# Kernel optimization log

Measured on AMD Instinct MI355X. Metric: run time of the kernel, lower is better.

Reference implementation:

```python
import jax, jax.numpy as jnp
from jax import lax
import numpy as np

D_MODEL = 1024
BATCH = 2
SEQ = 8192
DEPTH = 1
DEC_BATCH = 128
DEC_SEQ = 8
PAST_LEN = 2048
PAGE_SIZE = 128

D_MIX = D_MODEL
HG_HEADS = 8
HG_DK = 64
HG_DV = 64
HG_QK = HG_HEADS * HG_DK
HG_WIDTH = HG_HEADS * HG_DV
HG_CHUNK = 64
SB_HEADS = 8
SB_DH = 64
SB_WIDTH = SB_HEADS * SB_DH
SB_QBLOCK = 128
SB_SCALE = SB_DH ** -0.5
SB_BIAS_INIT = -7.0
N_MEM = 256
CA_HEADS = 4
CA_DH = D_MODEL // CA_HEADS
D_FF = 2816
CONV_W = 3
RMS_EPS = 1e-6
D_IN = 2 * HG_QK + 2 * HG_WIDTH + 3 * SB_WIDTH


def rmsnorm(x, g):
    xf = x.astype(jnp.float32)
    y = xf * lax.rsqrt(jnp.mean(xf * xf, axis=-1, keepdims=True) + RMS_EPS)
    return (y * g.astype(jnp.float32)).astype(x.dtype)


def hgrn2_recurrence(q, logf, k, v, s0, chunk):
    n, t, h, dk = q.shape
    dv = v.shape[-1]
    nc = t // chunk

    def to_chunks(a):
        return a.reshape(n, nc, chunk, h, a.shape[-1]).transpose(1, 0, 2, 3, 4)

    causal = jnp.tril(jnp.ones((chunk, chunk), dtype=bool))[None, :, :, None, None]

    def step(s, inp):
        qc, lfc, kc, vc = inp
        b = jnp.cumsum(lfc, axis=1)
        o_inter = jnp.einsum('nthk,nhkv->nthv', qc * jnp.exp(b), s)
        diff = jnp.where(causal, b[:, :, None] - b[:, None, :], 0.0)
        decay = jnp.where(causal, jnp.exp(diff), 0.0)
        att = jnp.einsum('nthk,ntshk,nshk->nhts', qc, decay, kc)
        o_intra = jnp.einsum('nhts,nshv->nthv', att, vc)
        b_last = b[:, -1]
        s_new = jnp.exp(b_last)[..., None] * s + jnp.einsum(
            'nshk,nshv->nhkv', kc * jnp.exp(b_last[:, None] - b), vc)
        return s_new, o_inter + o_intra

    s_t, o = lax.scan(step, s0, (to_chunks(q), to_chunks(logf), to_chunks(k), to_chunks(v)))
    return o.transpose(1, 0, 2, 3, 4).reshape(n, t, h, dv), s_t


def sb_attend(q, k, v, bias, q_pos, k_pos):
    z = jnp.einsum('nqhd,nkhd->nhqk', q.astype(jnp.float32), k.astype(jnp.float32)) * SB_SCALE
    z = z + bias.astype(jnp.float32)[None, :, None, None]
    strict = (k_pos[None, :] < q_pos[:, None])[None, None]
    c = jnp.where(strict, jax.nn.log_sigmoid(-z), 0.0)
    later = lax.cumsum(c, axis=3, reverse=True) - c
    a = jnp.where(strict, jnp.exp(jax.nn.log_sigmoid(z) + later), 0.0)
    return jnp.einsum('nhqk,nkhd->nqhd', a, v.astype(jnp.float32))


def stick_breaking(q, k, v, bias, q_offset):
    n, t, h, d = q.shape
    qb = min(SB_QBLOCK, t)
    nb = t // qb
    k_pos = jnp.arange(k.shape[1])

    def one_block(i):
        q_blk = lax.dynamic_slice_in_dim(q, i * qb, qb, axis=1)
        q_pos = q_offset + i * qb + jnp.arange(qb)
        return sb_attend(q_blk, k, v, bias, q_pos, k_pos)

    o = lax.map(one_block, jnp.arange(nb))
    return o.transpose(1, 0, 2, 3, 4).reshape(n, t, h, d)


def token_mix(h, p, lb, s0, past_k, past_v, chunk):
    n, t, _ = h.shape
    f32 = jnp.float32
    proj = h @ p['w_in']
    sizes = [HG_QK, HG_QK, HG_WIDTH, HG_WIDTH, SB_WIDTH, SB_WIDTH, SB_WIDTH]
    cuts = [int(c) for c in np.cumsum(sizes)[:-1]]
    hq, hf, hi, hgate, sq, sk, sv = jnp.split(proj, cuts, axis=-1)
    q = hq.reshape(n, t, HG_HEADS, HG_DK).astype(f32)
    f = lb + (1.0 - lb) * jax.nn.sigmoid(hf.reshape(n, t, HG_HEADS, HG_DK).astype(f32))
    vin = hi.reshape(n, t, HG_HEADS, HG_DV).astype(f32)
    o_hg, s_t = hgrn2_recurrence(q, jnp.log(f), 1.0 - f, vin, s0.astype(f32), chunk)
    o_hg = o_hg * lax.rsqrt(jnp.mean(o_hg * o_hg, axis=-1, keepdims=True) + RMS_EPS)
    o_hg = o_hg.reshape(n, t, HG_WIDTH) * p['hg_norm'].astype(f32) * jax.nn.silu(hgate.astype(f32))
    qs = sq.reshape(n, t, SB_HEADS, SB_DH)
    ks = sk.reshape(n, t, SB_HEADS, SB_DH)
    vs = sv.reshape(n, t, SB_HEADS, SB_DH)
    if past_k is None:
        keys, vals, offset = ks, vs, 0
    else:
        keys = jnp.concatenate([past_k.astype(ks.dtype), ks], axis=1)
        vals = jnp.concatenate([past_v.astype(vs.dtype), vs], axis=1)
        offset = past_k.shape[1]
    o_sb = stick_breaking(qs, keys, vals, p['sb_bias'], offset).reshape(n, t, SB_WIDTH)
    mixed = jnp.concatenate([o_hg, o_sb], axis=-1).astype(h.dtype) @ p['w_o']
    return mixed, s_t, ks, vs


def cross_attend(h, mk, mv, p):
    n, t, _ = h.shape
    q = (h @ p['w_cq']).reshape(n, t, CA_HEADS, CA_DH)
    s = jnp.einsum('nthd,nmhd->nhtm', q.astype(jnp.float32), mk.astype(jnp.float32)) * (CA_DH ** -0.5)
    pr = jax.nn.softmax(s, axis=-1)
    o = jnp.einsum('nhtm,nmhd->nthd', pr, mv.astype(jnp.float32))
    return o.reshape(n, t, CA_HEADS * CA_DH).astype(h.dtype) @ p['w_co']


def conv_ffn(h, p, buf):
    t = h.shape[1]
    u = h @ p['w_up']
    ext = jnp.concatenate([buf.astype(u.dtype), u], axis=1)
    c = p['conv_b'] + sum(p['conv_w'][j] * ext[:, j:j + t] for j in range(CONV_W))
    gate, val = jnp.split(c, 2, axis=-1)
    y = (jax.nn.gelu(gate, approximate=True) * val) @ p['w_down']
    return y, ext[:, t:]


def layer_forward(x, p, lb, s0, past_k, past_v, buf, mk, mv, chunk):
    mixed, s_t, k_new, v_new = token_mix(rmsnorm(x, p['g_mix_pre']), p, lb, s0, past_k, past_v, chunk)
    x = x + rmsnorm(mixed, p['g_mix_post'])
    x = x + rmsnorm(cross_attend(rmsnorm(x, p['g_ca_pre']), mk, mv, p), p['g_ca_post'])
    y, buf_new = conv_ffn(rmsnorm(x, p['g_ffn_pre']), p, buf)
    x = x + rmsnorm(y, p['g_ffn_post'])
    return x, s_t, k_new, v_new, buf_new


def memory_kv(mem, g, w_ck, w_cv):
    n = mem.shape[0]
    mn = rmsnorm(mem, g)
    mk = (mn @ w_ck).reshape(n, N_MEM, CA_HEADS, CA_DH)
    mv = (mn @ w_cv).reshape(n, N_MEM, CA_HEADS, CA_DH)
    return mk, mv


def setup_inputs(seed: int = 0) -> dict:
    key = jax.random.key(seed)
    ks = jax.random.split(key, 32)
    f32 = jnp.float32

    def nrm(k, shape, scale):
        return jax.random.normal(k, shape, f32) * scale

    def gain(k, shape):
        return 1.0 + 0.1 * jax.random.normal(k, shape, f32)

    n_pages = PAST_LEN // PAGE_SIZE
    n_pool = (DEC_BATCH * n_pages * 5) // 4
    perm = jax.random.permutation(ks[0], n_pool)
    page_table = perm[:DEC_BATCH * n_pages].reshape(DEC_BATCH, n_pages).astype(jnp.int32)
    return {
        'x_prompt': nrm(ks[1], (BATCH, SEQ, D_MODEL), 1.0),
        'x_sample': nrm(ks[2], (DEC_BATCH, DEC_SEQ, D_MODEL), 1.0),
        'cache_sb_k': nrm(ks[3], (DEPTH, n_pool, PAGE_SIZE, SB_HEADS, SB_DH), 1.0),
        'cache_sb_v': nrm(ks[4], (DEPTH, n_pool, PAGE_SIZE, SB_HEADS, SB_DH), 1.0),
        'state_hgrn': nrm(ks[5], (DEPTH, DEC_BATCH, HG_HEADS, HG_DK, HG_DV), 0.5),
        'state_ffn_conv': nrm(ks[6], (DEPTH, DEC_BATCH, CONV_W - 1, 2 * D_FF), 1.0),
        'cache_mem_k': nrm(ks[7], (DEPTH, DEC_BATCH, N_MEM, CA_HEADS, CA_DH), 1.0),
        'cache_mem_v': nrm(ks[8], (DEPTH, DEC_BATCH, N_MEM, CA_HEADS, CA_DH), 1.0),
        'page_table': page_table,
        'mem_prompt': nrm(ks[9], (BATCH, N_MEM, D_MODEL), 1.0),
        'w_in': nrm(ks[10], (DEPTH, D_MODEL, D_IN), D_MODEL ** -0.5),
        'hg_norm': gain(ks[11], (DEPTH, HG_WIDTH)),
        'hg_lb': nrm(ks[12], (DEPTH + 1, HG_QK), 0.5),
        'sb_bias': SB_BIAS_INIT + nrm(ks[29], (DEPTH, SB_HEADS), 0.5),
        'w_o': nrm(ks[13], (DEPTH, D_MIX, D_MODEL), D_MIX ** -0.5),
        'g_mix_pre': gain(ks[14], (DEPTH, D_MODEL)),
        'g_mix_post': gain(ks[15], (DEPTH, D_MODEL)),
        'g_ca_pre': gain(ks[16], (DEPTH, D_MODEL)),
        'g_ca_post': gain(ks[17], (DEPTH, D_MODEL)),
        'g_mem': gain(ks[18], (DEPTH, D_MODEL)),
        'w_cq': nrm(ks[19], (DEPTH, D_MODEL, D_MODEL), D_MODEL ** -0.5),
        'w_ck': nrm(ks[20], (DEPTH, D_MODEL, D_MODEL), D_MODEL ** -0.5),
        'w_cv': nrm(ks[21], (DEPTH, D_MODEL, D_MODEL), D_MODEL ** -0.5),
        'w_co': nrm(ks[22], (DEPTH, D_MODEL, D_MODEL), D_MODEL ** -0.5),
        'g_ffn_pre': gain(ks[23], (DEPTH, D_MODEL)),
        'g_ffn_post': gain(ks[24], (DEPTH, D_MODEL)),
        'w_up': nrm(ks[25], (DEPTH, D_MODEL, 2 * D_FF), D_MODEL ** -0.5),
        'conv_w': nrm(ks[26], (DEPTH, CONV_W, 2 * D_FF), CONV_W ** -0.5),
        'conv_b': nrm(ks[27], (DEPTH, 2 * D_FF), 0.01),
        'w_down': nrm(ks[28], (DEPTH, D_FF, D_MODEL), D_FF ** -0.5),
    }


def reference(x_prompt, x_sample, cache_sb_k, cache_sb_v, state_hgrn, state_ffn_conv,
              cache_mem_k, cache_mem_v, page_table, mem_prompt,
              w_in, hg_norm, hg_lb, sb_bias, w_o, g_mix_pre, g_mix_post, g_ca_pre, g_ca_post, g_mem,
              w_cq, w_ck, w_cv, w_co, g_ffn_pre, g_ffn_post, w_up, conv_w, conv_b, w_down):
    n_prompt, seq_len, _ = x_prompt.shape
    n_dec, dec_len, _ = x_sample.shape
    n_pages = page_table.shape[1]
    past_len = n_pages * PAGE_SIZE
    lower_bounds = jnp.cumsum(jax.nn.softmax(hg_lb.astype(jnp.float32), axis=0), axis=0)

    yp, ys = x_prompt, x_sample
    kp_l, vp_l, sp_l, bp_l, mkp_l, mvp_l = [], [], [], [], [], []
    ks_l, vs_l, ss_l, bs_l = [], [], [], []
    for l in range(DEPTH):
        p = {'w_in': w_in[l], 'hg_norm': hg_norm[l], 'sb_bias': sb_bias[l], 'w_o': w_o[l],
             'g_mix_pre': g_mix_pre[l], 'g_mix_post': g_mix_post[l],
             'g_ca_pre': g_ca_pre[l], 'g_ca_post': g_ca_post[l],
             'w_cq': w_cq[l], 'w_co': w_co[l],
             'g_ffn_pre': g_ffn_pre[l], 'g_ffn_post': g_ffn_post[l],
             'w_up': w_up[l], 'conv_w': conv_w[l], 'conv_b': conv_b[l], 'w_down': w_down[l]}
        lb = lower_bounds[l].reshape(HG_HEADS, HG_DK)

        mk_p, mv_p = memory_kv(mem_prompt, g_mem[l], w_ck[l], w_cv[l])
        s0_p = jnp.zeros((n_prompt, HG_HEADS, HG_DK, HG_DV), jnp.float32)
        buf_p = jnp.zeros((n_prompt, CONV_W - 1, 2 * D_FF), x_prompt.dtype)
        yp, s_p, k_p, v_p, nb_p = layer_forward(yp, p, lb, s0_p, None, None, buf_p,
                                                mk_p, mv_p, min(HG_CHUNK, seq_len))

        past_k = cache_sb_k[l][page_table].reshape(n_dec, past_len, SB_HEADS, SB_DH)
        past_v = cache_sb_v[l][page_table].reshape(n_dec, past_len, SB_HEADS, SB_DH)
        ys, s_s, k_s, v_s, nb_s = layer_forward(ys, p, lb, state_hgrn[l], past_k, past_v,
                                                state_ffn_conv[l], cache_mem_k[l], cache_mem_v[l],
                                                dec_len)

        kp_l.append(k_p); vp_l.append(v_p); sp_l.append(s_p); bp_l.append(nb_p)
        mkp_l.append(mk_p); mvp_l.append(mv_p)
        ks_l.append(k_s); vs_l.append(v_s); ss_l.append(s_s); bs_l.append(nb_s)

    return (yp, ys,
            jnp.stack(kp_l), jnp.stack(vp_l), jnp.stack(sp_l), jnp.stack(bp_l),
            jnp.stack(mkp_l), jnp.stack(mvp_l),
            jnp.stack(ks_l), jnp.stack(vs_l), jnp.stack(ss_l), jnp.stack(bs_l))
```

## Files before the change

### kernel.hip

```cpp
#include <hip/hip_runtime.h>
#include <cstdio>
#include <cstdint>
namespace pg8 {
#define PG8_LAS __attribute__((address_space(3)))
typedef unsigned short bf16_t;
typedef short bf16x8 __attribute__((ext_vector_type(8)));
typedef float f32x4 __attribute__((ext_vector_type(4)));
typedef unsigned u32x4 __attribute__((ext_vector_type(4)));
constexpr int BM = 256, BK = 64, HALF = 128, HTB = HALF * BK * 2  , STAGE_BYTES = 8 * HTB, NXCD = 8, WGM = 8;

__host__ __device__ __forceinline__ int lds_byte(int r, int c) { const int st = (r >> 4) * 2 + (c >> 5), rr = r & 15, cc = c & 31, ob = rr * 64 + cc * 2; return st * 1024 + (ob ^ (((ob >> 9) & 1) << 5)); }
__host__ __device__ __forceinline__ void stage_rc(int b, int& R, int& C) { const int st = b / 1024, sb = b % 1024, swz = sb ^ (((sb >> 9) & 1) << 5); R = (st >> 1) * 16 + swz / 64; C = (st & 1) * 32 + (swz % 64) / 2; }
__host__ __device__ __forceinline__ int perm32(int rho) { const int n = rho >> 4, i = rho & 15; return 8 * (i >> 2) + 4 * n + (i & 3); }

struct Unit { int pm, pn; };
struct Gemm { const bf16_t* A; const bf16_t* Bt; int M, N, K; };

struct StaticOrder {
    int nM, nN, nwg, G, c;
    __host__ __device__ void init(int M, int N, int G_, int c_) { nM = M / BM; nN = N / BM; nwg = nM * nN; G = G_; c = c_; }
    __host__ __device__ bool next(int i, Unit& u) const {
        const long L = (long)i * G + c; if (L >= nwg) return false;
        int wgid = (int)L; { const int q = nwg / NXCD, r = nwg % NXCD, xcd = wgid % NXCD, off = wgid / NXCD; wgid = (xcd < r ? xcd * (q + 1) : r * (q + 1) + (xcd - r) * q) + off; }
        const int nig = WGM * nN, gid = wgid / nig, fm = gid * WGM, gsz = (nM - fm) < WGM ? (nM - fm) : WGM;
// ... 245 lines not shown

struct XcdBarrier {
    unsigned* bar; unsigned x;
    volatile LAS unsigned* st;
};

__device__ __forceinline__ XcdBarrier xcd_barrier_post(unsigned* bar, volatile LAS unsigned* st) {
    XcdBarrier b; b.bar = bar; b.x = xb_xcc_id(); b.st = st;
    if (threadIdx.x == 0) (void)xb_add(&bar[XB_XCNT(b.x)], 1u);
    return b;
}
__device__ __forceinline__ void xcd_barrier_complete(unsigned* bar, unsigned x, unsigned& nloc, unsigned& nx) {
    const unsigned G = gridDim.x * gridDim.y * gridDim.z;
    unsigned sum, cnt, mine, sp = 0u;
    for (;;) {
        sum = 0u; cnt = 0u; mine = 0u;
#pragma unroll
        for (unsigned j = 0; j < 16; ++j) { const unsigned c = xb_ld(&bar[XB_XCNT(j)]); sum += c; cnt += (c > 0u) ? 1u : 0u; mine = (j == x) ? c : mine; }
        if (sum == G) break;
        __builtin_amdgcn_s_sleep(1);
        if ((++sp & 255u) == 0u) { if (xb_ld(&bar[XB_TMO])) break; if (sp > XB_SPIN_CAP) { atomicAdd(&bar[XB_TMO], 1u); break; } }
    }
    nloc = mine > 0u ? mine : 1u; nx = cnt > 0u ? cnt : 1u;
}

__device__ __forceinline__ void xcd_barrier(const XcdBarrier& b) {
    asm volatile("s_waitcnt vmcnt(0)" ::: "memory");
    __syncthreads();
    if (threadIdx.x == 0) {
        unsigned* bar = b.bar;
        __builtin_amdgcn_s_waitcnt(0);
        unsigned nloc = b.st[0], nx = b.st[1];
        if (nloc == 0u) { xcd_barrier_complete(bar, b.x, nloc, nx); b.st[0] = nloc; b.st[1] = nx; }
        const unsigned old = xb_add(&bar[XB_XSUB(b.x)], 1u);
        const unsigned gen = old / nloc;
        if (old + 1u == (gen + 1u) * nloc) {
            __builtin_amdgcn_fence(__ATOMIC_RELEASE, "agent");
            asm volatile("s_waitcnt vmcnt(0)" ::: "memory");
            const unsigned og = xb_add(&bar[XB_TOP], 1u);
            const unsigned tg = og / nx;
            if (og + 1u == (tg + 1u) * nx) xb_add(&bar[XB_TOPGEN], 1u);
            else XB_SPIN(xb_ld(&bar[XB_TOPGEN]) == tg, bar);
            __builtin_amdgcn_fence(__ATOMIC_ACQUIRE, "agent");
            xb_add(&bar[XB_XGEN(b.x)], 1u);
            asm volatile("s_waitcnt vmcnt(0)" ::: "memory");
        } else {
            XB_SPIN(xb_ld(&bar[XB_XGEN(b.x)]) == gen, bar);
            __builtin_amdgcn_fence(__ATOMIC_ACQUIRE, "agent");
            asm volatile("s_waitcnt vmcnt(0)" ::: "memory");
        }
    }
    __syncthreads();
}
constexpr int NWAVES = 8, NTHREADS = 512;
constexpr int DM = 1024, SEQ = 8192, NBATCH = 2, MP = NBATCH * SEQ, NDEC = 128, TDEC = 8, MS = NDEC * TDEC, MT = MP + MS;
constexpr int DIN = 3584, HW = 512, NH = 8, HD = 64;
constexpr int NMEM = 256, CAH = 4, CAD = 256, DFF = 2816, DFF2 = 5632;
constexpr int PAST = 2048, PAGE = 128, NPAGES = 16;
constexpr float RMS_EPS = 1e-6f, LOG2E = 1.4426950408889634f;
constexpr float SQ_SCALE = 0.125f * LOG2E;
constexpr float CQ_SCALE = 0.0625f * LOG2E;
enum { I_XP = 0, I_XS, I_CK, I_CV, I_SH, I_SC, I_MK, I_MV, I_PT, I_MEM, I_WIN, I_HGN, I_HLB, I_SBB, I_WO, I_GMIXPRE, I_GMIXPOST, I_GCAPRE, I_GCAPOST, I_GMEM,
       I_WCQ, I_WCK, I_WCV, I_WCO, I_GFFNPRE, I_GFFNPOST, I_WUP, I_CONVW, I_CONVB, I_WDN, N_IN };
constexpr size_t O_YP = 0, O_YS = 16777216, O_KP = 17825792, O_VP = 26214400, O_HP = 34603008, O_CP = 34668544, O_MKP = 34691072, O_MVP = 35215360,
                 O_KS = 35739648, O_VS = 36263936, O_HS = 36788224, O_CS = 40982528, O_END = 42424320;
constexpr size_t MiB = 1u << 20;
constexpr size_t WS_CTL = 0, CTL_ZERO_BYTES = 1 * MiB;
constexpr size_t WS_WIN = 2 * MiB, WS_WO = 9 * MiB, WS_WCQ = 11 * MiB, WS_WCO = 13 * MiB, WS_WCKV = 15 * MiB, WS_WUP = 19 * MiB, WS_WDN = 30 * MiB;
constexpr size_t WS_LB = 36 * MiB, WS_MN = 37 * MiB, WS_MK = 38 * MiB, WS_MV = 39 * MiB;
constexpr size_t WS_H = 40 * MiB, WS_QH = 74 * MiB, WS_LF = 91 * MiB, WS_VH = 125 * MiB, WS_GH = 142 * MiB, WS_SQ = 159 * MiB, WS_SK = 176 * MiB, WS_SV = 193 * MiB;
constexpr size_t WS_OMIX = 210 * MiB, WS_BR = 244 * MiB, WS_X1 = 278 * MiB, WS_X2 = 346 * MiB, WS_QCA = 414 * MiB, WS_U = 448 * MiB, WS_G = 635 * MiB, WS_UCT = 730 * MiB, WS_DC = 762 * MiB, WS_SCT = 763 * MiB, WS_SBP = 780 * MiB, WS_END = 786 * MiB;
constexpr int CW_BAR = 4096;
constexpr int RING_OFF = 0, RING_BYTES = 162816, LDSCTL_OFF = RING_BYTES, MISC_OFF = LDSCTL_OFF + 320, LDS_BYTES = 163840;

typedef unsigned short bf16;
typedef unsigned v4u __attribute__((ext_vector_type(4)));
typedef unsigned v2u __attribute__((ext_vector_type(2)));
typedef float f32x4 __attribute__((ext_vector_type(4)));
using pg8::pk_bf16;
__device__ __forceinline__ float bf2f(unsigned short b) { return __uint_as_float((unsigned)b << 16); }
__device__ __forceinline__ float bflo(unsigned w) { return __uint_as_float(w << 16); }
__device__ __forceinline__ float bfhi(unsigned w) { return __uint_as_float(w & 0xffff0000u); }
__device__ __forceinline__ unsigned short f2bf(float f) { return (unsigned short)(pk_bf16(f, 0.f) & 0xffffu); }
__device__ __forceinline__ float wave_sum(float v) {
#pragma unroll
    for (int o = 1; o < 64; o <<= 1) v += __shfl_xor(v, o);
    return v;
}
__device__ __forceinline__ float rdlane(float v, int l) { return __uint_as_float((unsigned)__builtin_amdgcn_readlane((int)__float_as_uint(v), l)); }

struct Args { const void* in[N_IN]; float* out; unsigned char* ws; int ph_lo, ph_hi; };
struct Ctx { const void* const* in; float* out; unsigned char* ws; LAS unsigned char* lds; int tid, lane, wave, gw, ngw; };

__device__ __forceinline__ void p0_transpose_item(const float* W, int K, int N, bf16* WT, int row_off, LAS float* scr, int item, int lane) {
    const int nblk = N / 32, kb = item / nblk, nb = item % nblk, k0 = 64 * kb, n0 = 32 * nb;
#pragma unroll 8
    for (int i = 0; i < 32; ++i) { const int kk = 2 * i + (lane >> 5); scr[kk * 33 + (lane & 31)] = W[(size_t)(k0 + kk) * N + n0 + (lane & 31)]; }
    LDS_WAIT(); asm volatile("" ::: "memory");
    const int c = lane & 7;
#pragma unroll
    for (int j = 0; j < 4; ++j) { const int n = (lane >> 3) + 8 * j; const LAS float* s = scr + (8 * c) * 33 + n;
        v4u o; o.x = pk_bf16(s[0 * 33], s[1 * 33]); o.y = pk_bf16(s[2 * 33], s[3 * 33]); o.z = pk_bf16(s[4 * 33], s[5 * 33]); o.w = pk_bf16(s[6 * 33], s[7 * 33]);
        *(v4u*)(WT + (size_t)(row_off + n0 + n) * K + k0 + 8 * c) = o; }
    LDS_WAIT(); asm volatile("" ::: "memory");
}
__device__ __forceinline__ void rms_row_to_bf16(const float* xrow, const float* g, bf16* orow, int lane) {
// ... 485 lines not shown
    for (int t = 0; t < T; ++t) {
        const size_t off = (size_t)(rowbase + t) * HW + h * HD + lane;
        const float fk = __expf(LF[off]), kk = 1.f - fk, qk = bf2f(QH[off]), vd = bf2f(VH[off]), g = bf2f(GH[off]);
        float o = 0.f;
#pragma unroll
        for (int k = 0; k < 64; ++k) { const float f_ = rdlane(fk, k), k_ = rdlane(kk, k), q_ = rdlane(qk, k); S[k] = f_ * S[k] + k_ * vd; o += S[k] * q_; }
        const float r = rsqrtf(wave_sum(o * o) * (1.f / HD) + RMS_EPS);
        OMIX[(size_t)(rowbase + t) * DM + h * HD + lane] = f2bf(o * r * gn * (g / (1.f + __expf(-g))));
    }
#pragma unroll
    for (int k = 0; k < 64; ++k) Sout[k * 64 + lane] = S[k];
}
template <bool SAMPLE>
__device__ __forceinline__ void sb_query(const Ctx& C, int row, int h, int nkeys, int seq  ) {
    const bf16* SQ = (const bf16*)(C.ws + WS_SQ); const bf16* SK = (const bf16*)(C.ws + WS_SK); const bf16* SV = (const bf16*)(C.ws + WS_SV);
    const float* ck = (const float*)C.in[I_CK]; const float* cv = (const float*)C.in[I_CV]; const int* pt = (const int*)C.in[I_PT];
    bf16* OMIX = (bf16*)(C.ws + WS_OMIX);
    const int lane = C.lane; const float bias2 = ((const float*)C.in[I_SBB])[h] * LOG2E;
    float q[64];
    { const v4u* qp = (const v4u*)(SQ + (size_t)row * HW + h * HD);
#pragma unroll
      for (int c = 0; c < 8; ++c) { const v4u w = qp[c]; q[8 * c] = bflo(w.x); q[8 * c + 1] = bfhi(w.x); q[8 * c + 2] = bflo(w.y); q[8 * c + 3] = bfhi(w.y); q[8 * c + 4] = bflo(w.z); q[8 * c + 5] = bfhi(w.z); q[8 * c + 6] = bflo(w.w); q[8 * c + 7] = bfhi(w.w); } }
    float Cc = 1.f, o = 0.f;
    for (int base = nkeys > 0 ? ((nkeys - 1) & ~63) : -1; base >= 0; base -= 64) {
        const int j = base + lane; const bool valid = j < nkeys; const int jc = valid ? j : nkeys - 1;
        float z = 0.f;
        if (SAMPLE && jc < PAST) {
            const float* kr = ck + (((size_t)pt[seq * NPAGES + (jc >> 7)] * PAGE + (jc & 127)) * NH + h) * HD;
#pragma unroll
            for (int c = 0; c < 16; ++c) { const f32x4 w = ((const f32x4*)kr)[c]; z += q[4 * c] * w.x + q[4 * c + 1] * w.y + q[4 * c + 2] * w.z + q[4 * c + 3] * w.w; }
        } else {
            const size_t krow = SAMPLE ? (size_t)(MP + seq * TDEC + (jc - PAST)) : (size_t)seq * SEQ + jc;
            const v4u* kr = (const v4u*)(SK + krow * HW + h * HD);
#pragma unroll
            for (int c = 0; c < 8; ++c) { const v4u w = kr[c]; z += q[8 * c] * bflo(w.x) + q[8 * c + 1] * bfhi(w.x) + q[8 * c + 2] * bflo(w.y) + q[8 * c + 3] * bfhi(w.y) + q[8 * c + 4] * bflo(w.z) + q[8 * c + 5] * bfhi(w.z) + q[8 * c + 6] * bflo(w.w) + q[8 * c + 7] * bfhi(w.w); }
        }
        const float u = valid ? exp2f(z + bias2) : 0.f;
        float incl = 1.f / (1.f + u);
#pragma unroll
        for (int off = 1; off < 64; off <<= 1) { const float y = __shfl_down(incl, off); if (lane + off < 64) incl *= y; }
        const float a = u * incl * Cc;
        Cc *= __shfl(incl, 0);
        const int nk = nkeys - base < 64 ? nkeys - base : 64;
        for (int jj = 0; jj < nk; ++jj) {
            const float aj = __shfl(a, jj); const int jk = base + jj; float vv;
            if (SAMPLE && jk < PAST) vv = cv[(((size_t)pt[seq * NPAGES + (jk >> 7)] * PAGE + (jk & 127)) * NH + h) * HD + lane];
            else { const size_t vrow = SAMPLE ? (size_t)(MP + seq * TDEC + (jk - PAST)) : (size_t)seq * SEQ + jk; vv = bf2f(SV[vrow * HW + h * HD + lane]); }
            o += aj * vv;
        }
    }
    OMIX[(size_t)row * DM + HW + h * HD + lane] = f2bf(o);
}
__device__ __forceinline__ void p2_mix1(const Ctx& C) {
    for (int cid = C.gw; cid < NBATCH * NH * (SEQ / 64); cid += C.ngw) hgrn_h1(C, cid);
    const int w = C.gw, nw = C.ngw;
    for (int i = w; i < NDEC * NH; i += nw) { const int n = i / NH, h = i % NH; hgrn_chain(C, MP + n * TDEC, TDEC, h, (const float*)C.in[I_SH] + (size_t)i * 4096, C.out + O_HS + (size_t)i * 4096); }
    __syncthreads();
    sbs_phase(C);
    __syncthreads();
    sb_prompt_phase(C);
}
__device__ __forceinline__ void p4_mix3(const Ctx& C) {
    for (int cid = C.gw; cid < NBATCH * NH * (SEQ / 64); cid += C.ngw) hgrn_h3(C, cid);
}

__device__ __forceinline__ void thin_row(const float* xin, const bf16* br, const float* gpost, float* xout, const float* gpre, bf16* hrow, int lane) {
    const f32x4* xr = (const f32x4*)xin + lane; const v2u* bp = (const v2u*)br + lane; const f32x4* gp = (const f32x4*)gpost + lane;
    f32x4 b[4]; float s = 0.f;
#pragma unroll
    for (int j = 0; j < 4; ++j) { const v2u w = bp[64 * j]; b[j] = (f32x4){bflo(w.x), bfhi(w.x), bflo(w.y), bfhi(w.y)}; s += (b[j].x * b[j].x + b[j].y * b[j].y) + (b[j].z * b[j].z + b[j].w * b[j].w); }
    const float r = rsqrtf(wave_sum(s) * (1.f / DM) + RMS_EPS);
    float s2 = 0.f;
#pragma unroll
    for (int j = 0; j < 4; ++j) { b[j] = xr[64 * j] + b[j] * r * gp[64 * j]; s2 += (b[j].x * b[j].x + b[j].y * b[j].y) + (b[j].z * b[j].z + b[j].w * b[j].w); }
    f32x4* xo = (f32x4*)xout + lane;
#pragma unroll
    for (int j = 0; j < 4; ++j) xo[64 * j] = b[j];
    if (hrow) {
        const float r2 = rsqrtf(wave_sum(s2) * (1.f / DM) + RMS_EPS); const f32x4* g2 = (const f32x4*)gpre + lane; v2u* o8 = (v2u*)hrow + lane;
#pragma unroll
        for (int j = 0; j < 4; ++j) { const f32x4 gg = g2[64 * j]; v2u w; w.x = pk_bf16(b[j].x * r2 * gg.x, b[j].y * r2 * gg.y); w.y = pk_bf16(b[j].z * r2 * gg.z, b[j].w * r2 * gg.w); o8[64 * j] = w; }
    }
}
template <int WHICH>
__device__ __forceinline__ void p_thin(const Ctx& C) {
    const bf16* BR = (const bf16*)(C.ws + WS_BR); bf16* H = (bf16*)(C.ws + WS_H);
    float* X1 = (float*)(C.ws + WS_X1); float* X2 = (float*)(C.ws + WS_X2);
    const float* gpost = (const float*)C.in[WHICH == 0 ? I_GMIXPOST : WHICH == 1 ? I_GCAPOST : I_GFFNPOST];
    const float* gpre = (const float*)C.in[WHICH == 0 ? I_GCAPRE : I_GFFNPRE];
    for (int m = C.gw; m < MT; m += C.ngw) {
        const float* xin; float* xout;
        if (WHICH == 0) { xin = m < MP ? (const float*)C.in[I_XP] + (size_t)m * DM : (const float*)C.in[I_XS] + (size_t)(m - MP) * DM; xout = X1 + (size_t)m * DM; }
        else if (WHICH == 1) { xin = X1 + (size_t)m * DM; xout = X2 + (size_t)m * DM; }
        else { xin = X2 + (size_t)m * DM; xout = m < MP ? C.out + O_YP + (size_t)m * DM : C.out + O_YS + (size_t)(m - MP) * DM; }
        thin_row(xin, BR + (size_t)m * DM, gpost, xout, gpre, WHICH == 2 ? nullptr : H + (size_t)m * DM, C.lane);
    }
}

__device__ __forceinline__ void p6_naive(const Ctx& C) {
    const bf16* QCA = (const bf16*)(C.ws + WS_QCA); const bf16* MK = (const bf16*)(C.ws + WS_MK); const bf16* MV = (const bf16*)(C.ws + WS_MV);
    const float* cmk = (const float*)C.in[I_MK]; const float* cmv = (const float*)C.in[I_MV]; bf16* OCA = (bf16*)(C.ws + WS_OMIX);
    const int lane = C.lane;
    for (int it = C.gw; it < MT * CAH; it += C.ngw) {
        const int row = it >> 2, h = it & 3;
        const v2u qw = *((const v2u*)(QCA + (size_t)row * DM + h * CAD) + lane);
        const float q0 = bflo(qw.x), q1 = bfhi(qw.x), q2 = bflo(qw.y), q3 = bfhi(qw.y);
        float mx = -1e30f, l = 0.f, o0 = 0.f, o1 = 0.f, o2 = 0.f, o3 = 0.f;
        for (int m = 0; m < NMEM; ++m) {
            float k0, k1, k2, k3, v0, v1, v2, v3;
            if (row < MP) { const size_t off = ((size_t)((row >> 13) * NMEM + m)) * DM + h * CAD; const v2u kw = *((const v2u*)(MK + off) + lane), vw = *((const v2u*)(MV + off) + lane);
                k0 = bflo(kw.x); k1 = bfhi(kw.x); k2 = bflo(kw.y); k3 = bfhi(kw.y); v0 = bflo(vw.x); v1 = bfhi(vw.x); v2 = bflo(vw.y); v3 = bfhi(vw.y); }
            else { const size_t off = ((size_t)(((row - MP) >> 3) * NMEM + m)) * DM + h * CAD; const f32x4 kw = *((const f32x4*)(cmk + off) + lane), vw = *((const f32x4*)(cmv + off) + lane);
                k0 = kw.x; k1 = kw.y; k2 = kw.z; k3 = kw.w; v0 = vw.x; v1 = vw.y; v2 = vw.z; v3 = vw.w; }
            const float s = wave_sum(q0 * k0 + q1 * k1 + q2 * k2 + q3 * k3);
            const float mn = fmaxf(mx, s), sc = exp2f(mx - mn), p = exp2f(s - mn);
            l = l * sc + p; o0 = o0 * sc + p * v0; o1 = o1 * sc + p * v1; o2 = o2 * sc + p * v2; o3 = o3 * sc + p * v3; mx = mn;
        }
        const float il = 1.f / l; v2u w; w.x = pk_bf16(o0 * il, o1 * il); w.y = pk_bf16(o2 * il, o3 * il);
        *((v2u*)(OCA + (size_t)row * DM + h * CAD) + lane) = w;
    }
}

__device__ __forceinline__ float gelu_tanh(float x) { return x / (1.f + __expf(-1.5957691216057308f * (x + 0.044715f * x * x * x))); }
__device__ __forceinline__ void ld8(const bf16* p, float (&v)[8]) { const v4u w = *(const v4u*)p; v[0] = bflo(w.x); v[1] = bfhi(w.x); v[2] = bflo(w.y); v[3] = bfhi(w.y); v[4] = bflo(w.z); v[5] = bfhi(w.z); v[6] = bflo(w.w); v[7] = bfhi(w.w); }
__device__ __forceinline__ void ld8f(const float* p, float (&v)[8]) { const f32x4 a = *(const f32x4*)p, b = *(const f32x4*)(p + 4); v[0] = a.x; v[1] = a.y; v[2] = a.z; v[3] = a.w; v[4] = b.x; v[5] = b.y; v[6] = b.z; v[7] = b.w; }
__device__ __forceinline__ void p10_convgate(const Ctx& C) {
    const bf16* U = (const bf16*)(C.ws + WS_U); bf16* G = (bf16*)(C.ws + WS_G);
    const float* cw = (const float*)C.in[I_CONVW]; const float* cb = (const float*)C.in[I_CONVB]; const float* sc = (const float*)C.in[I_SC];
    constexpr int NCH = DFF / 8;
    const int gt = C.gw * 64 + C.lane, ngt = C.ngw * 64;
    for (int it = gt; it < MT * NCH; it += ngt) {
        const int row = it / NCH, c = (it % NCH) * 8;
        const int t = row < MP ? (row & (SEQ - 1)) : ((row - MP) & 7);
        float res[2][8];
#pragma unroll
        for (int half = 0; half < 2; ++half) {
            const int col = c + half * DFF;
            float u0[8], u1[8], u2[8], w0[8], w1[8], w2[8], bb[8];
            ld8(U + (size_t)row * DFF2 + col, u2);
            if (t >= 1) ld8(U + (size_t)(row - 1) * DFF2 + col, u1);
            else if (row < MP) {
#pragma unroll
                for (int e = 0; e < 8; ++e) u1[e] = 0.f;
            } else ld8f(sc + ((size_t)((row - MP) >> 3) * 2 + 1) * DFF2 + col, u1);
            if (t >= 2) ld8(U + (size_t)(row - 2) * DFF2 + col, u0);
            else if (row < MP) {
#pragma unroll
                for (int e = 0; e < 8; ++e) u0[e] = 0.f;
            } else ld8f(sc + ((size_t)((row - MP) >> 3) * 2 + t) * DFF2 + col, u0);
            ld8f(cw + col, w0); ld8f(cw + DFF2 + col, w1); ld8f(cw + 2 * DFF2 + col, w2); ld8f(cb + col, bb);
#pragma unroll
            for (int e = 0; e < 8; ++e) res[half][e] = bb[e] + w0[e] * u0[e] + w1[e] * u1[e] + w2[e] * u2[e];
        }
        v4u o;
        o.x = pk_bf16(gelu_tanh(res[0][0]) * res[1][0], gelu_tanh(res[0][1]) * res[1][1]); o.y = pk_bf16(gelu_tanh(res[0][2]) * res[1][2], gelu_tanh(res[0][3]) * res[1][3]);
        o.z = pk_bf16(gelu_tanh(res[0][4]) * res[1][4], gelu_tanh(res[0][5]) * res[1][5]); o.w = pk_bf16(gelu_tanh(res[0][6]) * res[1][6], gelu_tanh(res[0][7]) * res[1][7]);
        *(v4u*)(G + (size_t)row * DFF + c) = o;
    }
}
enum { PH_PRO = 0, PH_INPROJ, PH_MIX1, PH_SCAN, PH_MIX3, PH_OPROJ, PH_THIN0, PH_CQ, PH_CA, PH_CO, PH_THIN1, PH_UP, PH_CONV, PH_DOWN, PH_THIN2, NPH };
#ifndef MK_ONE_LAUNCH
#define MK_ONE_LAUNCH 1
#endif
__global__ void __launch_bounds__(NTHREADS, 2) fwd(Args args) {
    extern __shared__ __attribute__((aligned(16))) unsigned char lds_raw[];
    Ctx C;
    C.in = args.in; C.out = args.out; C.ws = args.ws; C.lds = (LAS unsigned char*)lds_raw;
    C.tid = threadIdx.x; C.lane = C.tid & 63; C.wave = __builtin_amdgcn_readfirstlane(C.tid >> 6);
    C.gw = blockIdx.x * NWAVES + C.wave; C.ngw = gridDim.x * NWAVES;
    const int G = gridDim.x, bid = blockIdx.x;
    volatile LAS unsigned* MISC = (volatile LAS unsigned*)(C.lds + MISC_OFF);
    for (int u = C.tid; u < (LDS_BYTES - LDSCTL_OFF) / 4; u += NTHREADS) ((LAS unsigned*)(C.lds + LDSCTL_OFF))[u] = 0u;
    __syncthreads();
    const int lo = args.ph_lo, hi = args.ph_hi;
    XcdBarrier bar; bar.bar = (unsigned*)(C.ws + WS_CTL) + CW_BAR; bar.x = 0; bar.st = nullptr;
    if (hi - lo > 1) bar = xcd_barrier_post((unsigned*)(C.ws + WS_CTL) + CW_BAR, MISC + 8);
#define IN(k) (lo <= (k) && (k) < hi)
#define SEAM(k) do { if (IN(k) && IN((k) + 1)) xcd_barrier(bar); } while (0)
    bf16* H = (bf16*)(C.ws + WS_H);
    if (IN(PH_PRO)) { p0_prologue(C); } SEAM(PH_PRO);
    if (IN(PH_INPROJ)) {
        { pg8::Gemm g{H, (const bf16*)(C.ws + WS_WIN), MT, DIN, DM}; pg8::StaticOrder S; S.init(MT, DIN, G, bid);
          pg8::EpiInProj E{(bf16*)(C.ws + WS_QH), (bf16*)(C.ws + WS_VH), (bf16*)(C.ws + WS_GH), (bf16*)(C.ws + WS_SQ), (bf16*)(C.ws + WS_SK), (bf16*)(C.ws + WS_SV), (float*)(C.ws + WS_LF),
                           (const float*)(C.ws + WS_LB), C.out + O_KP, C.out + O_VP, C.out + O_KS, C.out + O_VS, SQ_SCALE};
          pg8::gemm_phase<pg8::EpiInProj, pg8::StaticOrder, true, true>(C.lds + RING_OFF, g, S, E); }
        { pg8::Gemm g{(const bf16*)(C.ws + WS_MN), (const bf16*)(C.ws + WS_WCKV), NBATCH * NMEM, 2 * DM, DM}; pg8::StaticOrder S; S.init(NBATCH * NMEM, 2 * DM, G, (bid + G - 184 % G) % G);
          pg8::EpiMemKV E{(bf16*)(C.ws + WS_MK), (bf16*)(C.ws + WS_MV), C.out + O_MKP, C.out + O_MVP};
          pg8::gemm_phase<pg8::EpiMemKV, pg8::StaticOrder, true, true>(C.lds + RING_OFF, g, S, E); }
    } SEAM(PH_INPROJ);
    if (IN(PH_MIX1)) { p2_mix1(C); } SEAM(PH_MIX1);
    if (IN(PH_SCAN)) { hgrn_h2(C); sbs_combine(C); } SEAM(PH_SCAN);
    if (IN(PH_MIX3)) { p4_mix3(C); } SEAM(PH_MIX3);
    if (IN(PH_OPROJ)) { pg8::Gemm g{(const bf16*)(C.ws + WS_OMIX), (const bf16*)(C.ws + WS_WO), MT, DM, DM}; pg8::StaticOrder S; S.init(MT, DM, G, bid);
        pg8::EpiStore<false> E{(bf16*)(C.ws + WS_BR), DM, 1.f, nullptr};
        pg8::gemm_phase<pg8::EpiStore<false>, pg8::StaticOrder, true, true>(C.lds + RING_OFF, g, S, E); } SEAM(PH_OPROJ);
    if (IN(PH_THIN0)) { p_thin<0>(C); } SEAM(PH_THIN0);
    if (IN(PH_CQ)) { pg8::Gemm g{H, (const bf16*)(C.ws + WS_WCQ), MT, DM, DM}; pg8::StaticOrder S; S.init(MT, DM, G, bid);
        pg8::EpiStore<false> E{(bf16*)(C.ws + WS_QCA), DM, CQ_SCALE, nullptr};
        pg8::gemm_phase<pg8::EpiStore<false>, pg8::StaticOrder, true, true>(C.lds + RING_OFF, g, S, E); } SEAM(PH_CQ);
    if (IN(PH_CA)) { ca_phase(C); } SEAM(PH_CA);
    if (IN(PH_CO)) { pg8::Gemm g{(const bf16*)(C.ws + WS_OMIX), (const bf16*)(C.ws + WS_WCO), MT, DM, DM}; pg8::StaticOrder S; S.init(MT, DM, G, bid);
        pg8::EpiStore<false> E{(bf16*)(C.ws + WS_BR), DM, 1.f, nullptr};
        pg8::gemm_phase<pg8::EpiStore<false>, pg8::StaticOrder, true, true>(C.lds + RING_OFF, g, S, E); } SEAM(PH_CO);
    if (IN(PH_THIN1)) { p_thin<1>(C); } SEAM(PH_THIN1);
    if (IN(PH_UP)) { pg8::Gemm g{H, (const bf16*)(C.ws + WS_WUP), MT, DFF2, DM}; pg8::StaticOrder S; S.init(MT, DFF2, G, bid);
        pg8::EpiStore<true> E{(bf16*)(C.ws + WS_U), DFF2, 1.f, C.out};
        pg8::gemm_phase<pg8::EpiStore<true>, pg8::StaticOrder, true, true>(C.lds + RING_OFF, g, S, E); } SEAM(PH_UP);
    if (IN(PH_CONV)) { p10_convgate(C); } SEAM(PH_CONV);
    if (IN(PH_DOWN)) { pg8::Gemm g{(const bf16*)(C.ws + WS_G), (const bf16*)(C.ws + WS_WDN), MT, DM, DFF}; pg8::StaticOrder S; S.init(MT, DM, G, bid);
        pg8::EpiStore<false> E{(bf16*)(C.ws + WS_BR), DM, 1.f, nullptr};
        pg8::gemm_phase<pg8::EpiStore<false>, pg8::StaticOrder, true, true>(C.lds + RING_OFF, g, S, E); } SEAM(PH_DOWN);
    if (IN(PH_THIN2)) { p_thin<2>(C); }
#undef IN
#undef SEAM
}

extern "C" void kernel_launch(void* const* d_in, const int* in_sizes, int n_in, void* d_out, int out_size, void* d_ws, size_t ws_size, hipStream_t stream) {
    static int grid = 0;
    if (grid == 0) {
        if (n_in != N_IN || (size_t)out_size != O_END || ws_size < WS_END) { fprintf(stderr, "kernel_launch: unexpected problem: n_in %d out %d ws %zu\n", n_in, out_size, ws_size); grid = -1; return; }
        int dev = 0, cus = 0, per_cu = 0;
        if (hipGetDevice(&dev) != hipSuccess || hipDeviceGetAttribute(&cus, hipDeviceAttributeMultiprocessorCount, dev) != hipSuccess) { grid = -1; return; }
        if (hipFuncSetAttribute((const void*)fwd, hipFuncAttributeMaxDynamicSharedMemorySize, LDS_BYTES) != hipSuccess) { fprintf(stderr, "kernel_launch: hipFuncSetAttribute failed\n"); grid = -1; return; }
        if (hipOccupancyMaxActiveBlocksPerMultiprocessor(&per_cu, (const void*)fwd, NTHREADS, LDS_BYTES) != hipSuccess || per_cu < 1) fprintf(stderr, "kernel_launch: occupancy query says %d\n", per_cu);
        (void)hipGetLastError();
        grid = cus;
    }
    if (grid < 0) return;
    (void)hipMemsetAsync((char*)d_ws + WS_CTL, 0, CTL_ZERO_BYTES, stream);
    Args a{};
    for (int i = 0; i < N_IN; ++i) a.in[i] = d_in[i];
    a.out = (float*)d_out; a.ws = (unsigned char*)d_ws;
#if MK_ONE_LAUNCH
    a.ph_lo = 0; a.ph_hi = NPH;
    hipLaunchKernelGGL(fwd, dim3(grid), dim3(NTHREADS), LDS_BYTES, stream, a);
#else
    for (int p = 0; p < NPH; ++p) { a.ph_lo = p; a.ph_hi = p + 1; hipLaunchKernelGGL(fwd, dim3(grid), dim3(NTHREADS), LDS_BYTES, stream, a); }
#endif
}
```

Before: 1.654 ms.

## Slide conv-gate window over row segments and always run fused single launch

```diff
diff --git a/kernel.hip b/kernel.hip
--- a/kernel.hip
+++ b/kernel.hip
@@ -321,6 +321,7 @@
     }
     __syncthreads();
 }
+#define PROBE_PH -1
 constexpr int NWAVES = 8, NTHREADS = 512;
 constexpr int DM = 1024, SEQ = 8192, NBATCH = 2, MP = NBATCH * SEQ, NDEC = 128, TDEC = 8, MS = NDEC * TDEC, MT = MP + MS;
 constexpr int DIN = 3584, HW = 512, NH = 8, HD = 64;
@@ -912,13 +913,15 @@
     OMIX[(size_t)row * DM + HW + h * HD + lane] = f2bf(o);
 }
 __device__ __forceinline__ void p2_mix1(const Ctx& C) {
+    for (int rep = 0; rep < (PROBE_PH == 102 ? 2 : 1); ++rep) {
     for (int cid = C.gw; cid < NBATCH * NH * (SEQ / 64); cid += C.ngw) hgrn_h1(C, cid);
     const int w = C.gw, nw = C.ngw;
     for (int i = w; i < NDEC * NH; i += nw) { const int n = i / NH, h = i % NH; hgrn_chain(C, MP + n * TDEC, TDEC, h, (const float*)C.in[I_SH] + (size_t)i * 4096, C.out + O_HS + (size_t)i * 4096); }
+    }
     __syncthreads();
-    sbs_phase(C);
+    for (int rep = 0; rep < (PROBE_PH == 101 ? 2 : 1); ++rep) sbs_phase(C);
     __syncthreads();
-    sb_prompt_phase(C);
+    for (int rep = 0; rep < (PROBE_PH == 100 ? 2 : 1); ++rep) sb_prompt_phase(C);
 }
 __device__ __forceinline__ void p4_mix3(const Ctx& C) {
     for (int cid = C.gw; cid < NBATCH * NH * (SEQ / 64); cid += C.ngw) hgrn_h3(C, cid);
@@ -987,35 +990,41 @@
 __device__ __forceinline__ void p10_convgate(const Ctx& C) {
     const bf16* U = (const bf16*)(C.ws + WS_U); bf16* G = (bf16*)(C.ws + WS_G);
     const float* cw = (const float*)C.in[I_CONVW]; const float* cb = (const float*)C.in[I_CONVB]; const float* sc = (const float*)C.in[I_SC];
-    constexpr int NCH = DFF / 8;
+    constexpr int NCH = DFF / 8, NPI = (MP / 32) * NCH, NSI = NDEC * NCH;
     const int gt = C.gw * 64 + C.lane, ngt = C.ngw * 64;
-    for (int it = gt; it < MT * NCH; it += ngt) {
-        const int row = it / NCH, c = (it % NCH) * 8;
-        const int t = row < MP ? (row & (SEQ - 1)) : ((row - MP) & 7);
-        float res[2][8];
-#pragma unroll
-        for (int half = 0; half < 2; ++half) {
-            const int col = c + half * DFF;
-            float u0[8], u1[8], u2[8], w0[8], w1[8], w2[8], bb[8];
-            ld8(U + (size_t)row * DFF2 + col, u2);
-            if (t >= 1) ld8(U + (size_t)(row - 1) * DFF2 + col, u1);
-            else if (row < MP) {
-#pragma unroll
-                for (int e = 0; e < 8; ++e) u1[e] = 0.f;
-            } else ld8f(sc + ((size_t)((row - MP) >> 3) * 2 + 1) * DFF2 + col, u1);
-            if (t >= 2) ld8(U + (size_t)(row - 2) * DFF2 + col, u0);
-            else if (row < MP) {
-#pragma unroll
-                for (int e = 0; e < 8; ++e) u0[e] = 0.f;
-            } else ld8f(sc + ((size_t)((row - MP) >> 3) * 2 + t) * DFF2 + col, u0);
-            ld8f(cw + col, w0); ld8f(cw + DFF2 + col, w1); ld8f(cw + 2 * DFF2 + col, w2); ld8f(cb + col, bb);
-#pragma unroll
-            for (int e = 0; e < 8; ++e) res[half][e] = bb[e] + w0[e] * u0[e] + w1[e] * u1[e] + w2[e] * u2[e];
+    for (int it = gt; it < NPI + NSI; it += ngt) {
+        int row0, nrows, c; float m1[2][8], m2[2][8];
+        if (it < NPI) { const int seg = it / NCH; c = (it % NCH) * 8; row0 = seg * 32; nrows = 32;
+            if ((row0 & (SEQ - 1)) == 0) {
+#pragma unroll
+                for (int hf = 0; hf < 2; ++hf)
+#pragma unroll
+                    for (int e = 0; e < 8; ++e) { m1[hf][e] = 0.f; m2[hf][e] = 0.f; }
+            } else {
+#pragma unroll
+                for (int hf = 0; hf < 2; ++hf) { ld8(U + (size_t)(row0 - 1) * DFF2 + c + hf * DFF, m1[hf]); ld8(U + (size_t)(row0 - 2) * DFF2 + c + hf * DFF, m2[hf]); }
+            }
+        } else { const int j = it - NPI, n = j / NCH; c = (j % NCH) * 8; row0 = MP + n * TDEC; nrows = TDEC;
+#pragma unroll
+            for (int hf = 0; hf < 2; ++hf) { ld8f(sc + ((size_t)n * 2 + 1) * DFF2 + c + hf * DFF, m1[hf]); ld8f(sc + ((size_t)n * 2) * DFF2 + c + hf * DFF, m2[hf]); }
         }
-        v4u o;
-        o.x = pk_bf16(gelu_tanh(res[0][0]) * res[1][0], gelu_tanh(res[0][1]) * res[1][1]); o.y = pk_bf16(gelu_tanh(res[0][2]) * res[1][2], gelu_tanh(res[0][3]) * res[1][3]);
-        o.z = pk_bf16(gelu_tanh(res[0][4]) * res[1][4], gelu_tanh(res[0][5]) * res[1][5]); o.w = pk_bf16(gelu_tanh(res[0][6]) * res[1][6], gelu_tanh(res[0][7]) * res[1][7]);
-        *(v4u*)(G + (size_t)row * DFF + c) = o;
+        float w0[2][8], w1[2][8], w2[2][8], bb[2][8];
+#pragma unroll
+        for (int hf = 0; hf < 2; ++hf) { ld8f(cw + c + hf * DFF, w0[hf]); ld8f(cw + DFF2 + c + hf * DFF, w1[hf]); ld8f(cw + 2 * DFF2 + c + hf * DFF, w2[hf]); ld8f(cb + c + hf * DFF, bb[hf]); }
+        const bf16* up = U + (size_t)row0 * DFF2 + c; bf16* gp = G + (size_t)row0 * DFF + c;
+#pragma unroll 4
+        for (int r = 0; r < nrows; ++r) {
+            float u[2][8], res[2][8];
+            ld8(up + (size_t)r * DFF2, u[0]); ld8(up + (size_t)r * DFF2 + DFF, u[1]);
+#pragma unroll
+            for (int hf = 0; hf < 2; ++hf)
+#pragma unroll
+                for (int e = 0; e < 8; ++e) { res[hf][e] = bb[hf][e] + w0[hf][e] * m2[hf][e] + w1[hf][e] * m1[hf][e] + w2[hf][e] * u[hf][e]; m2[hf][e] = m1[hf][e]; m1[hf][e] = u[hf][e]; }
+            v4u o;
+            o.x = pk_bf16(gelu_tanh(res[0][0]) * res[1][0], gelu_tanh(res[0][1]) * res[1][1]); o.y = pk_bf16(gelu_tanh(res[0][2]) * res[1][2], gelu_tanh(res[0][3]) * res[1][3]);
+            o.z = pk_bf16(gelu_tanh(res[0][4]) * res[1][4], gelu_tanh(res[0][5]) * res[1][5]); o.w = pk_bf16(gelu_tanh(res[0][6]) * res[1][6], gelu_tanh(res[0][7]) * res[1][7]);
+            *(v4u*)(gp + (size_t)r * DFF) = o;
+        }
     }
 }
 enum { PH_PRO = 0, PH_INPROJ, PH_MIX1, PH_SCAN, PH_MIX3, PH_OPROJ, PH_THIN0, PH_CQ, PH_CA, PH_CO, PH_THIN1, PH_UP, PH_CONV, PH_DOWN, PH_THIN2, NPH };
@@ -1034,44 +1043,44 @@
     __syncthreads();
     const int lo = args.ph_lo, hi = args.ph_hi;
     XcdBarrier bar; bar.bar = (unsigned*)(C.ws + WS_CTL) + CW_BAR; bar.x = 0; bar.st = nullptr;
-    if (hi - lo > 1) bar = xcd_barrier_post((unsigned*)(C.ws + WS_CTL) + CW_BAR, MISC + 8);
+    bar = xcd_barrier_post((unsigned*)(C.ws + WS_CTL) + CW_BAR, MISC + 8);
 #define IN(k) (lo <= (k) && (k) < hi)
 #define SEAM(k) do { if (IN(k) && IN((k) + 1)) xcd_barrier(bar); } while (0)
+#define PHASE(k, ...) do { if (IN(k)) { __VA_ARGS__ if constexpr (PROBE_PH == (k)) { __VA_ARGS__ } } } while (0)
     bf16* H = (bf16*)(C.ws + WS_H);
-    if (IN(PH_PRO)) { p0_prologue(C); } SEAM(PH_PRO);
-    if (IN(PH_INPROJ)) {
-        { pg8::Gemm g{H, (const bf16*)(C.ws + WS_WIN), MT, DIN, DM}; pg8::StaticOrder S; S.init(MT, DIN, G, bid);
+    PHASE(PH_PRO, p0_prologue(C);); SEAM(PH_PRO);
+    PHASE(PH_INPROJ, { pg8::Gemm g{H, (const bf16*)(C.ws + WS_WIN), MT, DIN, DM}; pg8::StaticOrder S; S.init(MT, DIN, G, bid);
           pg8::EpiInProj E{(bf16*)(C.ws + WS_QH), (bf16*)(C.ws + WS_VH), (bf16*)(C.ws + WS_GH), (bf16*)(C.ws + WS_SQ), (bf16*)(C.ws + WS_SK), (bf16*)(C.ws + WS_SV), (float*)(C.ws + WS_LF),
                            (const float*)(C.ws + WS_LB), C.out + O_KP, C.out + O_VP, C.out + O_KS, C.out + O_VS, SQ_SCALE};
           pg8::gemm_phase<pg8::EpiInProj, pg8::StaticOrder, true, true>(C.lds + RING_OFF, g, S, E); }
         { pg8::Gemm g{(const bf16*)(C.ws + WS_MN), (const bf16*)(C.ws + WS_WCKV), NBATCH * NMEM, 2 * DM, DM}; pg8::StaticOrder S; S.init(NBATCH * NMEM, 2 * DM, G, (bid + G - 184 % G) % G);
           pg8::EpiMemKV E{(bf16*)(C.ws + WS_MK), (bf16*)(C.ws + WS_MV), C.out + O_MKP, C.out + O_MVP};
-          pg8::gemm_phase<pg8::EpiMemKV, pg8::StaticOrder, true, true>(C.lds + RING_OFF, g, S, E); }
-    } SEAM(PH_INPROJ);
-    if (IN(PH_MIX1)) { p2_mix1(C); } SEAM(PH_MIX1);
-    if (IN(PH_SCAN)) { hgrn_h2(C); sbs_combine(C); } SEAM(PH_SCAN);
-    if (IN(PH_MIX3)) { p4_mix3(C); } SEAM(PH_MIX3);
-    if (IN(PH_OPROJ)) { pg8::Gemm g{(const bf16*)(C.ws + WS_OMIX), (const bf16*)(C.ws + WS_WO), MT, DM, DM}; pg8::StaticOrder S; S.init(MT, DM, G, bid);
+          pg8::gemm_phase<pg8::EpiMemKV, pg8::StaticOrder, true, true>(C.lds + RING_OFF, g, S, E); }); SEAM(PH_INPROJ);
+    PHASE(PH_MIX1, p2_mix1(C);); SEAM(PH_MIX1);
+    PHASE(PH_SCAN, hgrn_h2(C); sbs_combine(C);); SEAM(PH_SCAN);
+    PHASE(PH_MIX3, p4_mix3(C);); SEAM(PH_MIX3);
+    PHASE(PH_OPROJ, pg8::Gemm g{(const bf16*)(C.ws + WS_OMIX), (const bf16*)(C.ws + WS_WO), MT, DM, DM}; pg8::StaticOrder S; S.init(MT, DM, G, bid);
         pg8::EpiStore<false> E{(bf16*)(C.ws + WS_BR), DM, 1.f, nullptr};
-        pg8::gemm_phase<pg8::EpiStore<false>, pg8::StaticOrder, true, true>(C.lds + RING_OFF, g, S, E); } SEAM(PH_OPROJ);
-    if (IN(PH_THIN0)) { p_thin<0>(C); } SEAM(PH_THIN0);
-    if (IN(PH_CQ)) { pg8::Gemm g{H, (const bf16*)(C.ws + WS_WCQ), MT, DM, DM}; pg8::StaticOrder S; S.init(MT, DM, G, bid);
+        pg8::gemm_phase<pg8::EpiStore<false>, pg8::StaticOrder, true, true>(C.lds + RING_OFF, g, S, E);); SEAM(PH_OPROJ);
+    PHASE(PH_THIN0, p_thin<0>(C);); SEAM(PH_THIN0);
+    PHASE(PH_CQ, pg8::Gemm g{H, (const bf16*)(C.ws + WS_WCQ), MT, DM, DM}; pg8::StaticOrder S; S.init(MT, DM, G, bid);
         pg8::EpiStore<false> E{(bf16*)(C.ws + WS_QCA), DM, CQ_SCALE, nullptr};
-        pg8::gemm_phase<pg8::EpiStore<false>, pg8::StaticOrder, true, true>(C.lds + RING_OFF, g, S, E); } SEAM(PH_CQ);
-    if (IN(PH_CA)) { ca_phase(C); } SEAM(PH_CA);
-    if (IN(PH_CO)) { pg8::Gemm g{(const bf16*)(C.ws + WS_OMIX), (const bf16*)(C.ws + WS_WCO), MT, DM, DM}; pg8::StaticOrder S; S.init(MT, DM, G, bid);
+        pg8::gemm_phase<pg8::EpiStore<false>, pg8::StaticOrder, true, true>(C.lds + RING_OFF, g, S, E);); SEAM(PH_CQ);
+    PHASE(PH_CA, ca_phase(C);); SEAM(PH_CA);
+    PHASE(PH_CO, pg8::Gemm g{(const bf16*)(C.ws + WS_OMIX), (const bf16*)(C.ws + WS_WCO), MT, DM, DM}; pg8::StaticOrder S; S.init(MT, DM, G, bid);
         pg8::EpiStore<false> E{(bf16*)(C.ws + WS_BR), DM, 1.f, nullptr};
-        pg8::gemm_phase<pg8::EpiStore<false>, pg8::StaticOrder, true, true>(C.lds + RING_OFF, g, S, E); } SEAM(PH_CO);
-    if (IN(PH_THIN1)) { p_thin<1>(C); } SEAM(PH_THIN1);
-    if (IN(PH_UP)) { pg8::Gemm g{H, (const bf16*)(C.ws + WS_WUP), MT, DFF2, DM}; pg8::StaticOrder S; S.init(MT, DFF2, G, bid);
+        pg8::gemm_phase<pg8::EpiStore<false>, pg8::StaticOrder, true, true>(C.lds + RING_OFF, g, S, E);); SEAM(PH_CO);
+    PHASE(PH_THIN1, p_thin<1>(C);); SEAM(PH_THIN1);
+    PHASE(PH_UP, pg8::Gemm g{H, (const bf16*)(C.ws + WS_WUP), MT, DFF2, DM}; pg8::StaticOrder S; S.init(MT, DFF2, G, bid);
         pg8::EpiStore<true> E{(bf16*)(C.ws + WS_U), DFF2, 1.f, C.out};
-        pg8::gemm_phase<pg8::EpiStore<true>, pg8::StaticOrder, true, true>(C.lds + RING_OFF, g, S, E); } SEAM(PH_UP);
-    if (IN(PH_CONV)) { p10_convgate(C); } SEAM(PH_CONV);
-    if (IN(PH_DOWN)) { pg8::Gemm g{(const bf16*)(C.ws + WS_G), (const bf16*)(C.ws + WS_WDN), MT, DM, DFF}; pg8::StaticOrder S; S.init(MT, DM, G, bid);
+        pg8::gemm_phase<pg8::EpiStore<true>, pg8::StaticOrder, true, true>(C.lds + RING_OFF, g, S, E);); SEAM(PH_UP);
+    PHASE(PH_CONV, p10_convgate(C);); SEAM(PH_CONV);
+    PHASE(PH_DOWN, pg8::Gemm g{(const bf16*)(C.ws + WS_G), (const bf16*)(C.ws + WS_WDN), MT, DM, DFF}; pg8::StaticOrder S; S.init(MT, DM, G, bid);
         pg8::EpiStore<false> E{(bf16*)(C.ws + WS_BR), DM, 1.f, nullptr};
-        pg8::gemm_phase<pg8::EpiStore<false>, pg8::StaticOrder, true, true>(C.lds + RING_OFF, g, S, E); } SEAM(PH_DOWN);
-    if (IN(PH_THIN2)) { p_thin<2>(C); }
+        pg8::gemm_phase<pg8::EpiStore<false>, pg8::StaticOrder, true, true>(C.lds + RING_OFF, g, S, E);); SEAM(PH_DOWN);
+    PHASE(PH_THIN2, p_thin<2>(C););
 #undef IN
+#undef PHASE
 #undef SEAM
 }
 
@@ -1091,10 +1100,6 @@
     Args a{};
     for (int i = 0; i < N_IN; ++i) a.in[i] = d_in[i];
     a.out = (float*)d_out; a.ws = (unsigned char*)d_ws;
-#if MK_ONE_LAUNCH
     a.ph_lo = 0; a.ph_hi = NPH;
     hipLaunchKernelGGL(fwd, dim3(grid), dim3(NTHREADS), LDS_BYTES, stream, a);
-#else
-    for (int p = 0; p < NPH; ++p) { a.ph_lo = p; a.ph_hi = p + 1; hipLaunchKernelGGL(fwd, dim3(grid), dim3(NTHREADS), LDS_BYTES, stream, a); }
-#endif
-}
+}
```

Result: faster. 1.611 ms (-2.6%).
